# Performance work log

Measured on AMD Instinct MI355X. Metric: run time of the kernel, lower is better.

The kernel has to match this reference:

```python
import math
import jax
import jax.numpy as jnp
from jax import lax
import numpy as np

D_MODEL = 1024
BATCH = 2
SEQ = 8192
DEPTH = 2
DEC_BATCH = 16
DEC_SEQ = 4096

BRANCH_W = 512
N_BRANCH = 4
RWKV_HEADS = 8
RWKV_HD = 64
W_LORA = 64
A_LORA = 64
G_LORA = 128
DIFF_HEADS = 4
DIFF_HD = 64
DIFF_VD = 128
ROPE_DIM = DIFF_HD // 4
ROPE_THETA = 500000.0
Q_BLOCK = 128
FNET_GROUPS = 4
FNET_GD = BRANCH_W // FNET_GROUPS
POOL_GROUPS = 4
POOL_GD = BRANCH_W // POOL_GROUPS
POOL_WINDOWS = (2, 4, 8, 16)
D_FF = 2816
LN_EPS = 1e-5
LNX_EPS = 64e-5
RMS_EPS = 1e-5

RWKV_COLS = 3 * BRANCH_W + 2 * W_LORA + 2 * A_LORA + G_LORA
DIFF_COLS = 2 * DIFF_HEADS * 2 * DIFF_HD + DIFF_HEADS * DIFF_VD
FNET_COLS = BRANCH_W
POOL_COLS = BRANCH_W
GATE_COLS = N_BRANCH * D_MODEL
OFF_DIFF = RWKV_COLS
OFF_FNET = OFF_DIFF + DIFF_COLS
OFF_POOL = OFF_FNET + FNET_COLS
OFF_GATE = OFF_POOL + POOL_COLS
N_IN = OFF_GATE + GATE_COLS


def layer_norm(x, g=None, b=None, eps=LN_EPS):
    xf = x.astype(jnp.float32)
    mu = jnp.mean(xf, axis=-1, keepdims=True)
    var = jnp.mean(jnp.square(xf - mu), axis=-1, keepdims=True)
    y = (xf - mu) * lax.rsqrt(var + eps)
    if g is not None:
        y = y * g.astype(jnp.float32) + b.astype(jnp.float32)
    return y.astype(x.dtype)


def swiglu(h, w_in, w_out):
    u = h @ w_in
    a, b = jnp.split(u, 2, axis=-1)
    return (jax.nn.silu(a) * b) @ w_out


def centred_shift(t):
    tp = jnp.pad(t, ((0, 0), (1, 1), (0, 0)))
    return 0.5 * (tp[:, :-2] + tp[:, 2:])


def wkv7_scan(r, w, k, v, kk, a, reverse):
    B, S, H, N = r.shape
    tm = lambda t: jnp.swapaxes(t, 0, 1)

    def step(state, inp):
        r_t, w_t, k_t, v_t, kk_t, a_t = inp
        sa = jnp.einsum('bhvk,bhk->bhv', state, -kk_t)
        state = (state * w_t[:, :, None, :]
                 + sa[..., None] * (kk_t * a_t)[:, :, None, :]
                 + v_t[..., None] * k_t[:, :, None, :])
        y = jnp.einsum('bhvk,bhk->bhv', state, r_t)
        return state, y

    s0 = jnp.zeros((B, H, N, N), jnp.float32)
    _, ys = lax.scan(step, s0, (tm(r), tm(w), tm(k), tm(v), tm(kk), tm(a)), reverse=reverse)
    return tm(ys)


def rwkv7_mixer(p, mu, w0, w2, a0, a2, g2, k_k, k_a, r_k, lnx_g, lnx_b):
    dt = p.dtype
    B, S, _ = p.shape
    p = p.astype(jnp.float32)
    p = p + (centred_shift(p) - p) * mu
    sizes = (BRANCH_W, BRANCH_W, BRANCH_W, W_LORA, W_LORA, A_LORA, A_LORA)
    r, k, v, w1f, w1b, a1f, a1b, g1 = jnp.split(p, list(np.cumsum(sizes)), axis=-1)
    heads = lambda t: t.reshape(B, S, RWKV_HEADS, RWKV_HD)
    kk = heads(k * k_k)
    kk = kk / jnp.maximum(jnp.sqrt(jnp.sum(kk * kk, axis=-1, keepdims=True)), 1e-12)
    y = 0.0
    k_sum = 0.0
    for d, (w1, a1) in enumerate(((w1f, a1f), (w1b, a1b))):
        w_log = -jax.nn.softplus(-(w0[d] + jnp.tanh(w1) @ w2[d])) - 0.5
        decay = jnp.exp(-jnp.exp(w_log))
        a = jax.nn.sigmoid(a0[d] + a1 @ a2[d])
        k_d = k * (1.0 + (a - 1.0) * k_a)
        y = y + wkv7_scan(heads(r), heads(decay), heads(k_d), heads(v), kk, heads(a), reverse=(d == 1))
        k_sum = k_sum + k_d
    ym = jnp.mean(y, axis=-1, keepdims=True)
    yv = jnp.mean(jnp.square(y - ym), axis=-1, keepdims=True)
    y = ((y - ym) * lax.rsqrt(yv + LNX_EPS)).reshape(B, S, BRANCH_W) * lnx_g + lnx_b
    bonus = jnp.sum(heads(r * (0.5 * k_sum) * r_k), axis=-1, keepdims=True) * heads(v)
    y = y + bonus.reshape(B, S, BRANCH_W)
    g = jax.nn.sigmoid(g1) @ g2
    return (y * g).astype(dt)


def rope_tables(S):
    inv = ROPE_THETA ** (-jnp.arange(0, ROPE_DIM, 2, dtype=jnp.float32) / ROPE_DIM)
    ang = jnp.arange(S, dtype=jnp.float32)[:, None] * inv[None, :]
    return jnp.cos(ang), jnp.sin(ang)


def apply_partial_rope(x, cos, sin):
    half = ROPE_DIM // 2
    c = cos[None, :, None, None, :]
    s = sin[None, :, None, None, :]
    xr = x[..., :ROPE_DIM].astype(jnp.float32)
    x1, x2 = xr[..., :half], xr[..., half:]
    rot = jnp.concatenate([x1 * c - x2 * s, x1 * s + x2 * c], axis=-1).astype(x.dtype)
    return jnp.concatenate([rot, x[..., ROPE_DIM:]], axis=-1)


def diff_attention(p, lam, norm_g, lam_init):
    B, S, _ = p.shape
    H = DIFF_HEADS
    nq = H * 2 * DIFF_HD
    q = p[..., :nq].reshape(B, S, H, 2, DIFF_HD)
    k = p[..., nq:2 * nq].reshape(B, S, H, 2, DIFF_HD)
    v = p[..., 2 * nq:].reshape(B, S, H, DIFF_VD)
    cos, sin = rope_tables(S)
    q = apply_partial_rope(q, cos, sin)
    k = apply_partial_rope(k, cos, sin)
    q = q.transpose(0, 2, 3, 1, 4) * (DIFF_HD ** -0.5)
    k = k.transpose(0, 2, 3, 1, 4)
    v = v.transpose(0, 2, 1, 3)
    lf = lam.astype(jnp.float32)
    lam_full = jnp.exp(jnp.sum(lf[0] * lf[1])) - jnp.exp(jnp.sum(lf[2] * lf[3])) + lam_init
    nb = S // Q_BLOCK
    qb = q.reshape(B, H, 2, nb, Q_BLOCK, DIFF_HD).transpose(3, 0, 1, 2, 4, 5)

    def attend(qblk):
        s = jnp.einsum('bhjqd,bhjkd->bhjqk', qblk, k, preferred_element_type=jnp.float32)
        pr = jax.nn.softmax(s, axis=-1)
        a = pr[:, :, 0] - lam_full * pr[:, :, 1]
        return jnp.einsum('bhqk,bhkv->bhqv', a.astype(v.dtype), v)

    o = lax.map(attend, qb)
    o = o.transpose(1, 0, 3, 2, 4).reshape(B, S, H, DIFF_VD).astype(jnp.float32)
    o = o * lax.rsqrt(jnp.mean(o * o, axis=-1, keepdims=True) + RMS_EPS) * norm_g * (1.0 - lam_init)
    return o.reshape(B, S, H * DIFF_VD).astype(p.dtype)


def fourier_mixer(p):
    B, S, _ = p.shape
    xg = p.reshape(B, S, FNET_GROUPS, FNET_GD).astype(jnp.float32)
    f = jnp.fft.fftn(xg, axes=(1, 3), norm='ortho').real
    return f.reshape(B, S, FNET_COLS).astype(p.dtype)


def pool_mixer(p, scale):
    B, S, _ = p.shape
    xg = p.reshape(B, S, POOL_GROUPS, POOL_GD).astype(jnp.float32)
    cs = jnp.concatenate([jnp.zeros((B, 1, POOL_GROUPS, POOL_GD), jnp.float32), jnp.cumsum(xg, axis=1)], axis=1)
    half = jnp.array([w // 2 for w in POOL_WINDOWS], jnp.int32)[None, :]
    t = jnp.arange(S, dtype=jnp.int32)[:, None]
    lo = jnp.clip(t - half, 0, S)
    hi = jnp.clip(t + half, 0, S)
    gi = jnp.arange(POOL_GROUPS, dtype=jnp.int32)[None, :]
    win_sum = cs[:, hi, gi, :] - cs[:, lo, gi, :]
    count = (hi - lo).astype(jnp.float32)[None, :, :, None]
    pooled = win_sum / count - xg
    return (pooled.reshape(B, S, POOL_COLS) * scale).astype(p.dtype)


def encoder_layer(x, c, lam_init, ada_w, ada_b, ln_g, ln_b, ffa_w_in, ffa_w_out, ffb_w_in, ffb_w_out,
                  w_in, rwkv_mu, rwkv_w0, rwkv_w2, rwkv_a0, rwkv_a2, rwkv_g2, rwkv_kk, rwkv_ka, rwkv_rk,
                  rwkv_lnx_g, rwkv_lnx_b, diff_lam, diff_norm_g, pool_scale, w_branch, w_out):
    B, S, D = x.shape
    alpha = (2.0 * DEPTH) ** 0.25
    mod = (jax.nn.silu(c) @ ada_w + ada_b).reshape(B, 9, 1, D)

    def modulate(t, j):
        return layer_norm(t) * (1.0 + mod[:, 3 * j + 1]) + mod[:, 3 * j]

    def post(t, update, j):
        return layer_norm(alpha * t + (1.0 + mod[:, 3 * j + 2]) * update, ln_g[j], ln_b[j])

    x = post(x, 0.5 * swiglu(modulate(x, 0), ffa_w_in, ffa_w_out), 0)
    h = modulate(x, 1)
    p = h @ w_in
    y_rwkv = rwkv7_mixer(p[..., :OFF_DIFF], rwkv_mu, rwkv_w0, rwkv_w2, rwkv_a0, rwkv_a2, rwkv_g2,
                         rwkv_kk, rwkv_ka, rwkv_rk, rwkv_lnx_g, rwkv_lnx_b)
    y_diff = diff_attention(p[..., OFF_DIFF:OFF_FNET], diff_lam, diff_norm_g, lam_init)
    y_fnet = fourier_mixer(p[..., OFF_FNET:OFF_POOL])
    y_pool = pool_mixer(p[..., OFF_POOL:OFF_GATE], pool_scale)
    gates = jax.nn.sigmoid(p[..., OFF_GATE:].astype(jnp.float32)).astype(x.dtype).reshape(B, S, N_BRANCH, D)
    branches = jnp.stack([y_rwkv, y_diff, y_fnet, y_pool], axis=2)
    proj = jnp.einsum('bsnc,ncd->bsnd', branches, w_branch)
    merged = jnp.sum(gates * proj, axis=2)
    x = post(x, merged @ w_out, 1)
    x = post(x, 0.5 * swiglu(modulate(x, 2), ffb_w_in, ffb_w_out), 2)
    return x


def setup_inputs(seed: int = 0) -> dict:
    key = jax.random.key(seed)
    ks = jax.random.split(key, 32)
    f32 = jnp.float32
    nrm = lambda k, shape, s: jax.random.normal(k, shape, f32) * s
    beta = (8.0 * DEPTH) ** -0.25
    D = D_MODEL
    return {
        'x_prompt': nrm(ks[0], (BATCH, SEQ, D), 1.0),
        'x_sample': nrm(ks[1], (DEC_BATCH, DEC_SEQ, D), 1.0),
        'c_prompt': nrm(ks[2], (BATCH, D), 1.0),
        'c_sample': nrm(ks[3], (DEC_BATCH, D), 1.0),
        'ada_w': nrm(ks[4], (DEPTH, D, 9 * D), 0.1 * D ** -0.5),
        'ada_b': nrm(ks[5], (DEPTH, 9 * D), 0.01),
        'ln_g': 1.0 + nrm(ks[6], (DEPTH, 3, D), 0.05),
        'ln_b': nrm(ks[7], (DEPTH, 3, D), 0.02),
        'ffa_w_in': nrm(ks[8], (DEPTH, D, 2 * D_FF), D ** -0.5),
        'ffa_w_out': nrm(ks[9], (DEPTH, D_FF, D), beta * D_FF ** -0.5),
        'ffb_w_in': nrm(ks[10], (DEPTH, D, 2 * D_FF), D ** -0.5),
        'ffb_w_out': nrm(ks[11], (DEPTH, D_FF, D), beta * D_FF ** -0.5),
        'w_in': nrm(ks[12], (DEPTH, D, N_IN), D ** -0.5),
        'rwkv_mu': jax.random.uniform(ks[13], (DEPTH, RWKV_COLS), f32),
        'rwkv_w0': nrm(ks[14], (DEPTH, 2, BRANCH_W), 0.5),
        'rwkv_w2': nrm(ks[15], (DEPTH, 2, W_LORA, BRANCH_W), 0.5 * W_LORA ** -0.5),
        'rwkv_a0': nrm(ks[16], (DEPTH, 2, BRANCH_W), 0.3),
        'rwkv_a2': nrm(ks[17], (DEPTH, 2, A_LORA, BRANCH_W), 0.5 * A_LORA ** -0.5),
        'rwkv_g2': nrm(ks[18], (DEPTH, G_LORA, BRANCH_W), G_LORA ** -0.5),
        'rwkv_kk': 0.85 + nrm(ks[19], (DEPTH, BRANCH_W), 0.05),
        'rwkv_ka': 1.0 + nrm(ks[20], (DEPTH, BRANCH_W), 0.05),
        'rwkv_rk': nrm(ks[21], (DEPTH, BRANCH_W), 0.3),
        'rwkv_lnx_g': 1.0 + nrm(ks[22], (DEPTH, BRANCH_W), 0.05),
        'rwkv_lnx_b': nrm(ks[23], (DEPTH, BRANCH_W), 0.02),
        'diff_lam': nrm(ks[24], (DEPTH, 4, DIFF_HD), 0.1),
        'diff_norm_g': 1.0 + nrm(ks[25], (DEPTH, DIFF_VD), 0.05),
        'pool_scale': 1.0 + nrm(ks[26], (DEPTH, POOL_COLS), 0.1),
        'w_branch': nrm(ks[27], (DEPTH, N_BRANCH, BRANCH_W, D), BRANCH_W ** -0.5),
        'w_out': nrm(ks[28], (DEPTH, D, D), beta * D ** -0.5),
    }

# ... rest of the reference not shown
```

## Files before the change

### kernel.hip

```cpp
#include <hip/hip_runtime.h>
#include <hip/hip_cooperative_groups.h>
#include <cstdio>
#include <cstdint>
namespace cg = cooperative_groups;

typedef unsigned short bf16_t;
typedef _Float16 f16;
typedef short bf16x8 __attribute__((ext_vector_type(8)));
typedef float f32x4 __attribute__((ext_vector_type(4)));
typedef unsigned u32x4 __attribute__((ext_vector_type(4)));
typedef unsigned u32x2 __attribute__((ext_vector_type(2)));
typedef float f32x2 __attribute__((ext_vector_type(2)));

#ifndef ONE_LAUNCH
#define ONE_LAUNCH 1
#endif
#ifndef PROBE_MASK
#define PROBE_MASK 0
#endif

constexpr int TP = 40960;
constexpr int NPASS = 2;
constexpr int NSEQ = 9;
constexpr int MT = TP / 128;
// ... 468 lines not shown
#pragma unroll
                                for (int r = 0; r < 4; ++r) {
                                    const float invlo = r == 0 ? 1.0f : r == 1 ? 0.1939227432012558f : r == 2 ? 0.03760603070259094f : 0.007292664609849453f;
                                    const float invhi = r == 0 ? 0.0014142135623842478f : r == 1 ? 0.00027424818836152554f : r == 2 ? 5.3182957344688475e-05f : 1.0313385246263351e-05f;
                                    const float ang = (float)pos * ((fq & 1) ? invhi : invlo);
                                    const float hi = ang * 0.15915493667125702f;
                                    const float lo = __builtin_fmaf(ang, 0.15915493667125702f, -hi) + ang * 6.4206382432985265e-09f;
                                    const float rr = (hi - floorf(hi)) + lo;
                                    const float cs = __builtin_amdgcn_cosf(rr), sn = __builtin_amdgcn_sinf(rr);
                                    const float other = __shfl_xor(v[r], 32);
                                    v[r] = (fq < 2) ? (v[r] * cs - other * sn) : (other * sn + v[r] * cs);
                                }
                            }
                            bf16_t* dst = (tn < 19) ? Qb : Kb;
                            const float sc = (tn < 19) ? 0.125f * 1.44269504088896f : 1.0f;
                            u32x2 w; w.x = pack2bf(v[0] * sc, v[1] * sc); w.y = pack2bf(v[2] * sc, v[3] * sc);
                            *(u32x2*)(dst + (size_t)lt0 * 512 + ((size_t)hc * S + pos) * 64 + d) = w;
                        } else if (tn < 27) {
                            const int nv = col - 2944;
                            bf16_t* vb = Vt + (size_t)lt0 * 512 + (size_t)nv * S + pos;
                            vb[0] = f2bf(v[0]); vb[(size_t)S] = f2bf(v[1]); vb[(size_t)2 * S] = f2bf(v[2]); vb[(size_t)3 * S] = f2bf(v[3]);
                        } else if (tn < 31) {
                            const int nz = col - 3456, g = nz >> 7, cc = (nz & 127) >> 1;
                            f16x2 z0, z1; z0[0] = (f16)v[0]; z0[1] = (f16)v[1]; z1[0] = (f16)v[2]; z1[1] = (f16)v[3];
                            f16x2* zb = (f16x2*)Zc + (size_t)lt0 * 256;
                            zb[(size_t)(g * 64 + cc) * S + pos] = z0;
                            zb[(size_t)(g * 64 + cc + 1) * S + pos] = z1;
                        } else {
                            f16x4 h; h[0] = (f16)v[0]; h[1] = (f16)v[1]; h[2] = (f16)v[2]; h[3] = (f16)v[3];
                            *(f16x4*)(poolp + (size_t)lt * 512 + (col - 3968)) = h;
                        }
                    }
                    asm volatile("" ::: "memory");
                }
        }
    }
}

__device__ __forceinline__ float shiftv(const f16* __restrict__ raw, int lt, int t, int S, int col, float mu) {
    const float p = (float)raw[(size_t)lt * 1920 + col];
    const float pr = t > 0 ? (float)raw[(size_t)(lt - 1) * 1920 + col] : 0.f;
    const float nx = t < S - 1 ? (float)raw[(size_t)(lt + 1) * 1920 + col] : 0.f;
    return p + (0.5f * (pr + nx) - p) * mu;
}

typedef f16 f16x4_t __attribute__((ext_vector_type(4)));
typedef f16 f16x8_t __attribute__((ext_vector_type(8)));
__device__ __forceinline__ void lin_pool_phase(const Ctx& C, const PV& P, int layer) {
    unsigned char* R = P.ws + WS_R;
    const f16* raw = (const f16*)(R + R_RAW); bf16_t* lin = (bf16_t*)(R + R_LIN);
    const f16* poolp = (const f16*)(R + R_POOLP); bf16_t* ypool = (bf16_t*)(R + R_YB) + 3 * SZ512;
    const float* mu = P.inp(13) + (size_t)layer * 1920; const float* pscale = P.inp(26) + (size_t)layer * 512;
    const int gsz = C.nblk * NT, gid = C.bid * NT + C.tid;
    for (int e = gid; e < TP * 96; e += gsz) {
        const int lt = e / 96, c = (e % 96) * 4, col = 1536 + c;
        const int pos = pos_of(lt), S = lt < 8192 ? 8192 : 4096;
        const f16x4_t p0 = *(const f16x4_t*)(raw + (size_t)lt * 1920 + col);
        const f16x4_t pm = *(const f16x4_t*)(raw + (size_t)(pos > 0 ? lt - 1 : lt) * 1920 + col);
        const f16x4_t pp = *(const f16x4_t*)(raw + (size_t)(pos < S - 1 ? lt + 1 : lt) * 1920 + col);
        const f32x4 m4 = *(const f32x4*)(mu + col);
        const float wm = pos > 0 ? 0.5f : 0.f, wp = pos < S - 1 ? 0.5f : 0.f;
        float o[4];
#pragma unroll
        for (int r = 0; r < 4; ++r) {
            const float p = (float)p0[r];
            float v = p + (wm * (float)pm[r] + wp * (float)pp[r] - p) * m4[r];
            if (c < 128) v = 1.0f - 2.0f / (__expf(2.0f * v) + 1.0f);
            else if (c >= 256) v = sigmoidf_(v);
            o[r] = v;
        }
        u32x2 w; w.x = pack2bf(o[0], o[1]); w.y = pack2bf(o[2], o[3]);
        *(u32x2*)(lin + (size_t)lt * 384 + c) = w;
    }
    for (int e = gid; e < TP * 128; e += gsz) {
        const int lt = e >> 7, c = (e & 127) * 4, g = c >> 7, half = 1 << g;
        const int pos = pos_of(lt), S = lt < 8192 ? 8192 : 4096;
        const int lo = max(pos - half, 0), hi = min(pos + half, S);
        const f16* base = poolp + (size_t)(lt - pos) * 512 + c;
        float s0 = 0.f, s1 = 0.f, s2 = 0.f, s3 = 0.f;
#pragma unroll
        for (int o = -8; o < 8; ++o) {
            const int tt = pos + o;
            const bool in = (o >= -half) && (o < half) && tt >= 0 && tt < S;
            if (in) { const f16x4_t v = *(const f16x4_t*)(base + (size_t)tt * 512); s0 += (float)v[0]; s1 += (float)v[1]; s2 += (float)v[2]; s3 += (float)v[3]; }
        }
        const f16x4_t x = *(const f16x4_t*)(base + (size_t)pos * 512);
        const f32x4 ps = *(const f32x4*)(pscale + c);
        const float ic = 1.0f / (float)(hi - lo);
        u32x2 w; w.x = pack2bf((s0 * ic - (float)x[0]) * ps[0], (s1 * ic - (float)x[1]) * ps[1]); w.y = pack2bf((s2 * ic - (float)x[2]) * ps[2], (s3 * ic - (float)x[3]) * ps[3]);
        *(u32x2*)(ypool + (size_t)lt * 512 + c) = w;
    }
    {
        float* invn = (float*)(P.ws + WS_INVN);
        const float* k_k = P.inp(19) + (size_t)layer * 512;
        const int lane = C.tid & 63, wave = C.tid >> 6;
        for (int lt = C.bid * NWV + wave; lt < TP; lt += C.nblk * NWV) {
            const int pos = pos_of(lt), S = lt < 8192 ? 8192 : 4096;
            float ss[8];
#pragma unroll
            for (int h = 0; h < 8; ++h) {
                const int c = h * 64 + lane;
                const float k = shiftv(raw, lt, pos, S, 512 + c, mu[512 + c]) * k_k[c];
                ss[h] = k * k;
            }
#pragma unroll
            for (int h = 0; h < 8; ++h) ss[h] = wsum(ss[h]);
            if (lane < 8) {
                float sel = ss[0];
#pragma unroll
                for (int h = 1; h < 8; ++h) sel = lane == h ? ss[h] : sel;
                invn[(size_t)lt * 8 + lane] = 1.0f / fmaxf(sqrtf(sel), 1e-12f);
            }
        }
    }
}

__device__ __forceinline__ void lora_phase(const Ctx& C, const PV& P, int layer, unsigned char* smem) {
    unsigned char* R = P.ws + WS_R;
    const bf16_t* lin = (const bf16_t*)(R + R_LIN); f16* wa = (f16*)(R + R_WA); f16* gbuf = (f16*)(R + R_G);
    const bf16_t* W = wl(P, layer);
    const int lane = C.tid & 63, wave = (C.tid >> 6) & 3, wm = wave >> 1, wn = wave & 1, fr = lane & 15, fq = lane >> 4;
    for (int t2 = C.bid; t2 < 5 * MT * 2; t2 += C.nblk) {
        const int t = t2 * 2 + (C.tid >> 8);
        const int which = t / (MT * 4), tt = t % (MT * 4), tm = tt >> 2, tn = tt & 3;
        const bf16_t* Bt; int K, acol; const float* bias = nullptr; f16* dst;
        if (which < 2) { Bt = W + OW_W2T + (size_t)which * 512 * 64; K = 64; acol = which * 64; bias = P.inp(14) + (size_t)(layer * 2 + which) * 512; dst = wa + (size_t)which * SZ512; }
        else if (which < 4) { const int d = which - 2; Bt = W + OW_A2T + (size_t)d * 512 * 64; K = 64; acol = 128 + d * 64; bias = P.inp(16) + (size_t)(layer * 2 + d) * 512; dst = wa + (size_t)which * SZ512; }
        else { Bt = W + OW_G2T; K = 128; acol = 256; dst = gbuf; }
        f32x4 acc[4][4];
        gemm_core<4, true>(C, acc, lin + (size_t)tm * 128 * 384 + acol, 384, Bt + (size_t)tn * 128 * K, K, K, smem);
#pragma unroll
        for (int i = 0; i < 4; ++i) {
            const int lt = tm * 128 + wm * 64 + i * 16 + fr;
#pragma unroll
            for (int jn = 0; jn < 4; ++jn) {
                const int n = tn * 128 + wn * 64 + jn * 16 + fq * 4;
                typedef f16 f16x4 __attribute__((ext_vector_type(4)));
                f16x4 h;
#pragma unroll
                for (int r = 0; r < 4; ++r) {
                    float v = acc[i][jn][r];
                    if (which < 2) {
                        const float z = bias[n + r] + v;
                        v = __expf(-0.6065306597126334f * sigmoidf_(z));
                    } else if (which < 4) { v = sigmoidf_(bias[n + r] + v); }
                    h[r] = (f16)v;
                }
                *(f16x4*)(dst + (size_t)lt * 512 + n) = h;
            }
        }
    }
}

__device__ __forceinline__ void attn_items(const Ctx& C, const PV& P, int layer, int ctr_idx, unsigned char* smem) {
    unsigned char* R = P.ws + WS_R;
    const bf16_t* Qall = (const bf16_t*)(R + R_Q); const bf16_t* Kall = (const bf16_t*)(R + R_K); const bf16_t* Vall = (const bf16_t*)(R + R_VT);
    bf16_t* ydiff = (bf16_t*)(R + R_YB) + 1 * SZ512;
    const int tid = C.tid, lane = tid & 63, wave = tid >> 6, comp = wave & 1, rg = wave >> 1, fr = lane & 15, fq = lane >> 4;
    const float lam_init = layer == 0 ? 0.2f : (0.8f - 0.6f * 0.7408182206817179f);
    float lam_full;
    {
        const float* lm = P.inp(24) + (size_t)layer * 256;
        float s1 = 0.f, s2 = 0.f;
        for (int i = 0; i < 64; ++i) { s1 += lm[i] * lm[64 + i]; s2 += lm[128 + i] * lm[192 + i]; }
        lam_full = expf(s1) - expf(s2) + lam_init;
    }
    const float* normg = P.inp(25) + (size_t)layer * 128;
    unsigned* ctr = (unsigned*)(P.ws + WS_CTR) + ctr_idx;
    volatile unsigned* bc = (volatile unsigned*)(smem + 131088);
    for (;;) {
        __syncthreads();
        if (tid == 0) *bc = atomicAdd(ctr, 1u);
        __syncthreads();
        const int item = (int)*bc;
        if (item >= 1280) break;
        int sq, h, qb;
        if (item < 256) { sq = 0; h = item >> 6; qb = item & 63; } else { const int i2 = item - 256; sq = 1 + (i2 >> 7); h = (i2 >> 5) & 3; qb = i2 & 31; }
        const int lt0 = seqbase_of(sq), S = seqlen_of(sq);
        const bf16_t* Qb = Qall + (size_t)lt0 * 512; const bf16_t* Kb = Kall + (size_t)lt0 * 512; const bf16_t* Vb = Vall + (size_t)lt0 * 512 + (size_t)h * 128 * S;
        const int q0 = qb * 128 + rg * 32;
        bf16x8 bq[2][2];
#pragma unroll
        for (int qs = 0; qs < 2; ++qs)
#pragma unroll
            for (int ks = 0; ks < 2; ++ks) bq[qs][ks] = *(const bf16x8*)(Qb + ((size_t)(h * 2 + comp) * S + q0 + qs * 16 + fr) * 64 + ks * 32 + fq * 8);
        float m_run[2] = {-1e30f, -1e30f}, l_run[2] = {0.f, 0.f};
        f32x4 O[8][2];
#pragma unroll
        for (int a = 0; a < 8; ++a) { O[a][0] = (f32x4){0.f, 0.f, 0.f, 0.f}; O[a][1] = (f32x4){0.f, 0.f, 0.f, 0.f}; }
        u32x4 rk[2], rv[2];
        const int lrow = tid >> 3, lkc = (tid & 7) * 8;
#pragma unroll
        for (int i = 0; i < 2; ++i) {
            const int row = lrow + 64 * i, cm = row >> 6, key = row & 63;
            rk[i] = *(const u32x4*)(Kb + ((size_t)(h * 2 + cm) * S + key) * 64 + lkc);
            rv[i] = *(const u32x4*)(Vb + (size_t)row * S + lkc);
        }
        for (int kt0 = 0; kt0 < S; kt0 += 64) {
            __syncthreads();
#pragma unroll
            for (int i = 0; i < 2; ++i) {
                const int row = lrow + 64 * i;
                *(u32x4*)(smem + row * 144 + lkc * 2) = rk[i];
                *(u32x4*)(smem + 18432 + row * 144 + lkc * 2) = rv[i];
            }
            __syncthreads();
            if (kt0 + 64 < S) {
#pragma unroll
                for (int i = 0; i < 2; ++i) {
                    const int row = lrow + 64 * i, cm = row >> 6, key = row & 63;
                    rk[i] = *(const u32x4*)(Kb + ((size_t)(h * 2 + cm) * S + kt0 + 64 + key) * 64 + lkc);
                    rv[i] = *(const u32x4*)(Vb + (size_t)row * S + kt0 + 64 + lkc);
                }
            }
            f32x4 st[4][2];
#pragma unroll
            for (int t = 0; t < 4; ++t) {
                st[t][0] = (f32x4){0.f, 0.f, 0.f, 0.f}; st[t][1] = (f32x4){0.f, 0.f, 0.f, 0.f};
#pragma unroll
                for (int ks = 0; ks < 2; ++ks) {
                    const bf16x8 kf = *(const bf16x8*)(smem + (comp * 64 + t * 16 + fr) * 144 + (ks * 32 + fq * 8) * 2);
                    st[t][0] = __builtin_amdgcn_mfma_f32_16x16x32_bf16(kf, bq[0][ks], st[t][0], 0, 0, 0);
                    st[t][1] = __builtin_amdgcn_mfma_f32_16x16x32_bf16(kf, bq[1][ks], st[t][1], 0, 0, 0);
                }
            }
            bf16x8 pb[2][2];
#pragma unroll
            for (int qs = 0; qs < 2; ++qs) {
                float mx = -1e30f;
#pragma unroll
                for (int t = 0; t < 4; ++t)
#pragma unroll
                    for (int r = 0; r < 4; ++r) mx = fmaxf(mx, st[t][qs][r]);
                mx = fmaxf(mx, __shfl_xor(mx, 16)); mx = fmaxf(mx, __shfl_xor(mx, 32));
                const float mnew = fmaxf(m_run[qs], mx);
                const float alpha = __builtin_amdgcn_exp2f(m_run[qs] - mnew);
                m_run[qs] = mnew;
                float ls = 0.f;
                float pv[4][4];
#pragma unroll
                for (int t = 0; t < 4; ++t)
#pragma unroll
                    for (int r = 0; r < 4; ++r) { pv[t][r] = __builtin_amdgcn_exp2f(st[t][qs][r] - mnew); ls += pv[t][r]; }
                l_run[qs] = l_run[qs] * alpha + ls;
                if (__builtin_amdgcn_ballot_w64(alpha != 1.0f) != 0ull) {
#pragma unroll
                    for (int a = 0; a < 8; ++a) O[a][qs] = O[a][qs] * alpha;
                }
#pragma unroll
                for (int u = 0; u < 2; ++u) {
                    union { bf16x8 v; unsigned w[4]; } pk;
                    pk.w[0] = pack2bf(pv[2 * u][0], pv[2 * u][1]); pk.w[1] = pack2bf(pv[2 * u][2], pv[2 * u][3]);
                    pk.w[2] = pack2bf(pv[2 * u + 1][0], pv[2 * u + 1][1]); pk.w[3] = pack2bf(pv[2 * u + 1][2], pv[2 * u + 1][3]);
                    pb[qs][u] = pk.v;
                }
            }
#pragma unroll
            for (int u = 0; u < 2; ++u)
#pragma unroll
                for (int a = 0; a < 8; ++a) {
                    union { bf16x8 v; uint2 h[2]; } vf;
                    vf.h[0] = *(const uint2*)(smem + 18432 + (a * 16 + fr) * 144 + (u * 32 + fq * 4) * 2);
                    vf.h[1] = *(const uint2*)(smem + 18432 + (a * 16 + fr) * 144 + (u * 32 + 16 + fq * 4) * 2);
                    O[a][0] = __builtin_amdgcn_mfma_f32_16x16x32_bf16(vf.v, pb[0][u], O[a][0], 0, 0, 0);
                    O[a][1] = __builtin_amdgcn_mfma_f32_16x16x32_bf16(vf.v, pb[1][u], O[a][1], 0, 0, 0);
                }
        }
#pragma unroll
        for (int qs = 0; qs < 2; ++qs) {
            float l = l_run[qs]; l += __shfl_xor(l, 16); l += __shfl_xor(l, 32);
            const float inv = 1.0f / l;
#pragma unroll
            for (int a = 0; a < 8; ++a) O[a][qs] = O[a][qs] * inv;
        }
        __syncthreads();
        float* Ox = (float*)smem;
        if (comp == 1) {
#pragma unroll
            for (int qs = 0; qs < 2; ++qs)
#pragma unroll
                for (int a = 0; a < 8; ++a)
#pragma unroll
                    for (int r = 0; r < 4; ++r) Ox[(rg * 128 + a * 16 + fq * 4 + r) * 32 + qs * 16 + fr] = O[a][qs][r];
        }
        __syncthreads();
        if (comp == 0) {
#pragma unroll
            for (int qs = 0; qs < 2; ++qs) {
                float ss = 0.f;
#pragma unroll
                for (int a = 0; a < 8; ++a)
#pragma unroll
                    for (int r = 0; r < 4; ++r) {
                        const float o = O[a][qs][r] - lam_full * Ox[(rg * 128 + a * 16 + fq * 4 + r) * 32 + qs * 16 + fr];
                        O[a][qs][r] = o; ss += o * o;
                    }
                ss += __shfl_xor(ss, 16); ss += __shfl_xor(ss, 32);
                const float sc = rsqrtf(ss * (1.0f / 128.0f) + 1e-5f) * (1.0f - lam_init);
                const int lt = lt0 + q0 + qs * 16 + fr;
#pragma unroll
                for (int a = 0; a < 8; ++a) {
                    const int dv = a * 16 + fq * 4;
                    const float4 g = *(const float4*)(normg + dv);
                    uint2 w; w.x = pack2bf(O[a][qs][0] * sc * g.x, O[a][qs][1] * sc * g.y); w.y = pack2bf(O[a][qs][2] * sc * g.z, O[a][qs][3] * sc * g.w);
                    *(uint2*)(ydiff + (size_t)lt * 512 + h * 128 + dv) = w;
                }
            }
        }
    }
    __syncthreads();
}

__device__ __forceinline__ void fft_items(const Ctx& C, const PV& P, unsigned char* smem) {
    unsigned char* R = P.ws + WS_R;
    typedef f16 f16x2 __attribute__((ext_vector_type(2)));
    const f16x2* Zall = (const f16x2*)(R + R_ZC);
    bf16_t* yf = (bf16_t*)(R + R_YB) + 2 * SZ512;
    const float2* tw = (const float2*)(P.ws + WS_TW);
    float2* sm = (float2*)smem;
    const int tid = C.tid;
// ... 117 lines not shown
#pragma unroll
                    for (int u = 0; u < KT / 4; ++u)
#pragma unroll
                        for (int a5 = 0; a5 < 5; ++a5) nx[a5][u] = vp0[(i + 1) * 16 + a5 * CH * 16 + u];
                    nvv = vbuf[(i + 1) * 64 + row];
                }
                f32x2 acc2 = s[0] * kk2[0];
#pragma unroll
                for (int j = 1; j < KT / 2; ++j) acc2 = __builtin_elementwise_fma(s[j], kk2[j], acc2);
                float sa = acc2[0] + acc2[1];
                sa += dppf<0xB1>(sa); sa += dppf<0x4E>(sa); sa += dppf<0x141>(sa);
                if (TPR == 16) sa += dppf<0x140>(sa);
                sa = -sa;
                const f32x2 sa2 = (f32x2){sa, sa}, vv2 = (f32x2){vv, vv};
                f32x2 y2 = (f32x2){0.f, 0.f};
#pragma unroll
                for (int j = 0; j < KT / 2; ++j) {
                    s[j] = __builtin_elementwise_fma(s[j], w2[j], __builtin_elementwise_fma(sa2, b2[j], vv2 * kd2[j]));
                    y2 = __builtin_elementwise_fma(s[j], r2[j], y2);
                }
                float y = y2[0] + y2[1];
                y += dppf<0xB1>(y); y += dppf<0x4E>(y);
                yv[i] = y;
            }
            if ((q & 3) == 0) {
#pragma unroll
                for (int i = 0; i < CH; ++i) ybuf[i * 128 + row * YP + (q >> 2)] = yv[i];
            }
        }
        if (cix + 1 < nch) stage((cix + 1) * CH, smem + ((cix + 1) & 1) * 32768);
        __syncthreads();
        {
            const float* ybuf = (const float*)(buf + 24576);
#pragma unroll
            for (int j = 0; j < NV; ++j) {
                const int i = (ROWS == 32) ? (tid >> 5) : ((tid >> 6) + 8 * j), rr = vr, tstep = cix * CH + i, t = d == 0 ? tstep : S - 1 - tstep;
                float y = 0.f;
#pragma unroll
                for (int p = 0; p < YP; ++p) y += ybuf[i * 128 + rr * YP + p];
                ydst[(size_t)(lt0 + t) * 512 + h * 64 + row0 + rr] = (f16)y;
            }
        }
    }
    __syncthreads();
}

__device__ __forceinline__ void finish_phase(const Ctx& C, const PV& P, int layer) {
    unsigned char* R = P.ws + WS_R;
    const f16* raw = (const f16*)(R + R_RAW); const f16* wa = (const f16*)(R + R_WA); const f16* gbuf = (const f16*)(R + R_G); const f16* yfb = (const f16*)(R + R_YFB);
    bf16_t* yr = (bf16_t*)(R + R_YB);
    const float* mu = P.inp(13) + (size_t)layer * 1920; const float* k_a = P.inp(20) + (size_t)layer * 512; const float* r_k = P.inp(21) + (size_t)layer * 512;
    const float* lg = P.inp(22) + (size_t)layer * 512; const float* lb = P.inp(23) + (size_t)layer * 512;
    const int lane = C.tid & 63, wave = C.tid >> 6, c = lane * 8;
    for (int lt = C.bid * NWV + wave; lt < TP; lt += C.nblk * NWV) {
        const int pos = pos_of(lt), S = lt < 8192 ? 8192 : 4096;
        const size_t rm = (size_t)(pos > 0 ? lt - 1 : lt) * 1920, r0 = (size_t)lt * 1920, rp = (size_t)(pos < S - 1 ? lt + 1 : lt) * 1920;
        const float wm = pos > 0 ? 0.5f : 0.f, wp = pos < S - 1 ? 0.5f : 0.f;
        const f16x8_t rA = *(const f16x8_t*)(raw + rm + c), rB = *(const f16x8_t*)(raw + r0 + c), rC = *(const f16x8_t*)(raw + rp + c);
        const f16x8_t kA = *(const f16x8_t*)(raw + rm + 512 + c), kB = *(const f16x8_t*)(raw + r0 + 512 + c), kC = *(const f16x8_t*)(raw + rp + 512 + c);
        const f16x8_t vA = *(const f16x8_t*)(raw + rm + 1024 + c), vB = *(const f16x8_t*)(raw + r0 + 1024 + c), vC = *(const f16x8_t*)(raw + rp + 1024 + c);
        const f16x8_t af = *(const f16x8_t*)(wa + 2 * SZ512 + (size_t)lt * 512 + c), ab = *(const f16x8_t*)(wa + 3 * SZ512 + (size_t)lt * 512 + c);
        const f16x8_t gg = *(const f16x8_t*)(gbuf + (size_t)lt * 512 + c);
        const f16x8_t yF = *(const f16x8_t*)(yfb + (size_t)lt * 512 + c), yB = *(const f16x8_t*)(yfb + SZ512 + (size_t)lt * 512 + c);
        float y[8], vv[8], bsum = 0.f, ysum = 0.f;
#pragma unroll
        for (int j = 0; j < 8; ++j) {
            const float r_ = (float)rB[j], k_ = (float)kB[j], v_ = (float)vB[j];
            const float r = r_ + (wm * (float)rA[j] + wp * (float)rC[j] - r_) * mu[c + j];
            const float k = k_ + (wm * (float)kA[j] + wp * (float)kC[j] - k_) * mu[512 + c + j];
            vv[j] = v_ + (wm * (float)vA[j] + wp * (float)vC[j] - v_) * mu[1024 + c + j];
            const float ka = k_a[c + j];
            const float ksum = k * (1.f + ((float)af[j] - 1.f) * ka) + k * (1.f + ((float)ab[j] - 1.f) * ka);
            bsum += r * (0.5f * ksum) * r_k[c + j];
            y[j] = (float)yF[j] + (float)yB[j]; ysum += y[j];
        }
        const float ym = red8(ysum) * (1.0f / 64.0f);
        float q = 0.f;
#pragma unroll
        for (int j = 0; j < 8; ++j) { const float dy = y[j] - ym; q += dy * dy; }
        const float rs = rsqrtf(red8(q) * (1.0f / 64.0f) + 64e-5f);
        const float bonus = red8(bsum);
        float o[8];
#pragma unroll
        for (int j = 0; j < 8; ++j) o[j] = ((y[j] - ym) * rs * lg[c + j] + lb[c + j] + bonus * vv[j]) * (float)gg[j];
        u32x4 w; w.x = pack2bf(o[0], o[1]); w.y = pack2bf(o[2], o[3]); w.z = pack2bf(o[4], o[5]); w.w = pack2bf(o[6], o[7]);
        *(u32x4*)(yr + (size_t)lt * 512 + c) = w;
    }
}

__device__ __forceinline__ void gates_phase(const Ctx& C, const PV& P, int layer) {
    const bf16_t* hmod = (const bf16_t*)(P.ws + WS_HMOD);
    const bf16_t* Wt = wl(P, layer) + OW_WIN + (size_t)4480 * 1024;
    bf16_t* gates = (bf16_t*)(P.ws + WS_R + R_GATES);
    int pm, pn;
    for (int it = 0; tile_order(it, C.nblk, C.bid, TP / 256, 16, pm, pn); ++it) {
        f32x4 acc[2][2][4][2];
        gemm256(C, acc, hmod, Wt, 1024, pm * 256, pn * 256);
        int z2 = 0; asm volatile("" : "+s"(z2));
        const int tid2 = tid_now(C.wave_s, z2), lane = tid2 & 63, wid = tid2 >> 6, wr = wid >> 2, wc = wid & 3, fr = lane & 15, fq = lane >> 4;
#pragma unroll
        for (int ai = 0; ai < 2; ++ai)
#pragma unroll
            for (int m = 0; m < 4; ++m) {
                const int lt = pm * 256 + ai * 128 + wr * 64 + m * 16 + fr;
#pragma unroll
                for (int bj = 0; bj < 2; ++bj)
#pragma unroll
                    for (int n = 0; n < 2; ++n) {
                        const int col = pn * 256 + bj * 128 + wc * 32 + n * 16 + fq * 4;
                        const f32x4 v = acc[ai][bj][m][n];
                        u32x2 w; w.x = pack2bf(sigmoidf_(v[0]), sigmoidf_(v[1])); w.y = pack2bf(sigmoidf_(v[2]), sigmoidf_(v[3]));
                        *(u32x2*)(gates + (size_t)lt * 4096 + col) = w;
                    }
            }
    }
}
__device__ __forceinline__ void branch_phase(const Ctx& C, const PV& P, int layer) {
    unsigned char* R = P.ws + WS_R;
    const bf16_t* yb = (const bf16_t*)(R + R_YB); const bf16_t* gates = (const bf16_t*)(R + R_GATES);
    float* m32 = (float*)(R + R_M32); bf16_t* merged = (bf16_t*)(R + R_MERGED);
    const bf16_t* W = wl(P, layer) + OW_WBR;
    int pm, pn;
    for (int it = 0; tile_order(it, C.nblk, C.bid, TP / 256, 4, pm, pn); ++it) {
        for (int nb = 0; nb < 4; ++nb) {
            f32x4 acc[2][2][4][2];
            gemm256(C, acc, yb + (size_t)nb * SZ512, W + (size_t)nb * 1024 * 512, 512, pm * 256, pn * 256);
            int z2 = 0; asm volatile("" : "+s"(z2));
            const int tid2 = tid_now(C.wave_s, z2), lane = tid2 & 63, wid = tid2 >> 6, wr = wid >> 2, wc = wid & 3, fr = lane & 15, fq = lane >> 4;
#pragma unroll
            for (int ai = 0; ai < 2; ++ai)
#pragma unroll
                for (int m = 0; m < 4; ++m) {
                    const int lt = pm * 256 + ai * 128 + wr * 64 + m * 16 + fr;
#pragma unroll
                    for (int bj = 0; bj < 2; ++bj)
#pragma unroll
                        for (int n = 0; n < 2; ++n) {
                            const int col = pn * 256 + bj * 128 + wc * 32 + n * 16 + fq * 4;
                            const u32x2 gw = *(const u32x2*)(gates + (size_t)lt * 4096 + nb * 1024 + col);
// ... 162 lines not shown
```

Baseline: 22.99 ms.

## Double-buffer and wave-specialize diff-attention loop; batch loads in elementwise phases

The attention kernel now double-buffers the K/V shared-memory tiles and splits waves into two groups. One group computes scores and softmax (H1) on the current tile while the other runs the P·V MFMAs (H2) on the previous tile, so the two stages overlap across iterations. The lin/pool and RWKV output elementwise loops are also unrolled by two, with all global loads issued before any compute to raise memory-level parallelism. This costs double the LDS footprint and more registers, which may lower occupancy.

```diff
diff --git a/kernel.hip b/kernel.hip
--- a/kernel.hip
+++ b/kernel.hip
@@ -544,43 +544,63 @@
     const f16* poolp = (const f16*)(R + R_POOLP); bf16_t* ypool = (bf16_t*)(R + R_YB) + 3 * SZ512;
     const float* mu = P.inp(13) + (size_t)layer * 1920; const float* pscale = P.inp(26) + (size_t)layer * 512;
     const int gsz = C.nblk * NT, gid = C.bid * NT + C.tid;
-    for (int e = gid; e < TP * 96; e += gsz) {
-        const int lt = e / 96, c = (e % 96) * 4, col = 1536 + c;
-        const int pos = pos_of(lt), S = lt < 8192 ? 8192 : 4096;
-        const f16x4_t p0 = *(const f16x4_t*)(raw + (size_t)lt * 1920 + col);
-        const f16x4_t pm = *(const f16x4_t*)(raw + (size_t)(pos > 0 ? lt - 1 : lt) * 1920 + col);
-        const f16x4_t pp = *(const f16x4_t*)(raw + (size_t)(pos < S - 1 ? lt + 1 : lt) * 1920 + col);
-        const f32x4 m4 = *(const f32x4*)(mu + col);
-        const float wm = pos > 0 ? 0.5f : 0.f, wp = pos < S - 1 ? 0.5f : 0.f;
-        float o[4];
-#pragma unroll
-        for (int r = 0; r < 4; ++r) {
-            const float p = (float)p0[r];
-            float v = p + (wm * (float)pm[r] + wp * (float)pp[r] - p) * m4[r];
-            if (c < 128) v = 1.0f - 2.0f / (__expf(2.0f * v) + 1.0f);
-            else if (c >= 256) v = sigmoidf_(v);
-            o[r] = v;
-        }
-        u32x2 w; w.x = pack2bf(o[0], o[1]); w.y = pack2bf(o[2], o[3]);
-        *(u32x2*)(lin + (size_t)lt * 384 + c) = w;
-    }
-    for (int e = gid; e < TP * 128; e += gsz) {
-        const int lt = e >> 7, c = (e & 127) * 4, g = c >> 7, half = 1 << g;
-        const int pos = pos_of(lt), S = lt < 8192 ? 8192 : 4096;
-        const int lo = max(pos - half, 0), hi = min(pos + half, S);
-        const f16* base = poolp + (size_t)(lt - pos) * 512 + c;
-        float s0 = 0.f, s1 = 0.f, s2 = 0.f, s3 = 0.f;
-#pragma unroll
-        for (int o = -8; o < 8; ++o) {
-            const int tt = pos + o;
-            const bool in = (o >= -half) && (o < half) && tt >= 0 && tt < S;
-            if (in) { const f16x4_t v = *(const f16x4_t*)(base + (size_t)tt * 512); s0 += (float)v[0]; s1 += (float)v[1]; s2 += (float)v[2]; s3 += (float)v[3]; }
-        }
-        const f16x4_t x = *(const f16x4_t*)(base + (size_t)pos * 512);
-        const f32x4 ps = *(const f32x4*)(pscale + c);
-        const float ic = 1.0f / (float)(hi - lo);
-        u32x2 w; w.x = pack2bf((s0 * ic - (float)x[0]) * ps[0], (s1 * ic - (float)x[1]) * ps[1]); w.y = pack2bf((s2 * ic - (float)x[2]) * ps[2], (s3 * ic - (float)x[3]) * ps[3]);
-        *(u32x2*)(ypool + (size_t)lt * 512 + c) = w;
+    for (int e0 = gid; e0 < TP * 96; e0 += 2 * gsz) {
+        f16x4_t p0[2], pm[2], pp[2]; f32x4 m4[2]; int lt_[2], c_[2]; float wm_[2], wp_[2]; bool ok[2];
+#pragma unroll
+        for (int u = 0; u < 2; ++u) {
+            const int e1 = e0 + u * gsz; ok[u] = e1 < TP * 96; const int e = ok[u] ? e1 : e0;
+            const int lt = e / 96, c = (e % 96) * 4, col = 1536 + c;
+            const int pos = pos_of(lt), S = lt < 8192 ? 8192 : 4096;
+            lt_[u] = lt; c_[u] = c; wm_[u] = pos > 0 ? 0.5f : 0.f; wp_[u] = pos < S - 1 ? 0.5f : 0.f;
+            p0[u] = *(const f16x4_t*)(raw + (size_t)lt * 1920 + col);
+            pm[u] = *(const f16x4_t*)(raw + (size_t)(pos > 0 ? lt - 1 : lt) * 1920 + col);
+            pp[u] = *(const f16x4_t*)(raw + (size_t)(pos < S - 1 ? lt + 1 : lt) * 1920 + col);
+            m4[u] = *(const f32x4*)(mu + col);
+        }
+#pragma unroll
+        for (int u = 0; u < 2; ++u) {
+            float o[4];
+#pragma unroll
+            for (int r = 0; r < 4; ++r) {
+                const float p = (float)p0[u][r];
+                float v = p + (wm_[u] * (float)pm[u][r] + wp_[u] * (float)pp[u][r] - p) * m4[u][r];
+                if (c_[u] < 128) v = 1.0f - 2.0f / (__expf(2.0f * v) + 1.0f);
+                else if (c_[u] >= 256) v = sigmoidf_(v);
+                o[r] = v;
+            }
+            u32x2 w; w.x = pack2bf(o[0], o[1]); w.y = pack2bf(o[2], o[3]);
+            if (ok[u]) *(u32x2*)(lin + (size_t)lt_[u] * 384 + c_[u]) = w;
+        }
+    }
+    for (int e0 = gid; e0 < TP * 128; e0 += 2 * gsz) {
+        f16x4_t tv[2][16], xv[2]; int lt_[2], c_[2], cnt_[2]; bool ok[2];
+#pragma unroll
+        for (int u = 0; u < 2; ++u) {
+            const int e1 = e0 + u * gsz; ok[u] = e1 < TP * 128; const int e = ok[u] ? e1 : e0;
+            const int lt = e >> 7, c = (e & 127) * 4, g = c >> 7, half = 1 << g;
+            const int pos = pos_of(lt), S = lt < 8192 ? 8192 : 4096;
+            const int lo = max(pos - half, 0), hi = min(pos + half, S);
+            lt_[u] = lt; c_[u] = c; cnt_[u] = hi - lo;
+            const f16* base = poolp + (size_t)(lt - pos) * 512 + c;
+#pragma unroll
+            for (int o = -8; o < 8; ++o) {
+                const int tt = pos + o;
+                const bool in = (o >= -half) && (o < half) && tt >= 0 && tt < S;
+                f16x4_t z; z[0] = (f16)0.f; z[1] = (f16)0.f; z[2] = (f16)0.f; z[3] = (f16)0.f;
+                tv[u][o + 8] = in ? *(const f16x4_t*)(base + (size_t)tt * 512) : z;
+            }
+            xv[u] = *(const f16x4_t*)(base + (size_t)pos * 512);
+        }
+#pragma unroll
+        for (int u = 0; u < 2; ++u) {
+            float s0 = 0.f, s1 = 0.f, s2 = 0.f, s3 = 0.f;
+#pragma unroll
+            for (int o = 0; o < 16; ++o) { s0 += (float)tv[u][o][0]; s1 += (float)tv[u][o][1]; s2 += (float)tv[u][o][2]; s3 += (float)tv[u][o][3]; }
+            const f32x4 ps = *(const f32x4*)(pscale + c_[u]);
+            const float ic = 1.0f / (float)cnt_[u];
+            u32x2 w; w.x = pack2bf((s0 * ic - (float)xv[u][0]) * ps[0], (s1 * ic - (float)xv[u][1]) * ps[1]); w.y = pack2bf((s2 * ic - (float)xv[u][2]) * ps[2], (s3 * ic - (float)xv[u][3]) * ps[3]);
+            if (ok[u]) *(u32x2*)(ypool + (size_t)lt_[u] * 512 + c_[u]) = w;
+        }
     }
     {
         float* invn = (float*)(P.ws + WS_INVN);
@@ -682,41 +702,37 @@
         for (int a = 0; a < 8; ++a) { O[a][0] = (f32x4){0.f, 0.f, 0.f, 0.f}; O[a][1] = (f32x4){0.f, 0.f, 0.f, 0.f}; }
         u32x4 rk[2], rv[2];
         const int lrow = tid >> 3, lkc = (tid & 7) * 8;
-#pragma unroll
-        for (int i = 0; i < 2; ++i) {
-            const int row = lrow + 64 * i, cm = row >> 6, key = row & 63;
-            rk[i] = *(const u32x4*)(Kb + ((size_t)(h * 2 + cm) * S + key) * 64 + lkc);
-            rv[i] = *(const u32x4*)(Vb + (size_t)row * S + lkc);
-        }
-        for (int kt0 = 0; kt0 < S; kt0 += 64) {
-            __syncthreads();
+        auto gload = [&](int kt0) {
+#pragma unroll
+            for (int i = 0; i < 2; ++i) {
+                const int row = lrow + 64 * i, cm = row >> 6, key = row & 63;
+                rk[i] = *(const u32x4*)(Kb + ((size_t)(h * 2 + cm) * S + kt0 + key) * 64 + lkc);
+                rv[i] = *(const u32x4*)(Vb + (size_t)row * S + kt0 + lkc);
+            }
+        };
+        auto lstore = [&](int b) {
+            unsigned char* sb = smem + b * 36864;
 #pragma unroll
             for (int i = 0; i < 2; ++i) {
                 const int row = lrow + 64 * i;
-                *(u32x4*)(smem + row * 144 + lkc * 2) = rk[i];
-                *(u32x4*)(smem + 18432 + row * 144 + lkc * 2) = rv[i];
-            }
-            __syncthreads();
-            if (kt0 + 64 < S) {
-#pragma unroll
-                for (int i = 0; i < 2; ++i) {
-                    const int row = lrow + 64 * i, cm = row >> 6, key = row & 63;
-                    rk[i] = *(const u32x4*)(Kb + ((size_t)(h * 2 + cm) * S + kt0 + 64 + key) * 64 + lkc);
-                    rv[i] = *(const u32x4*)(Vb + (size_t)row * S + kt0 + 64 + lkc);
-                }
-            }
+                *(u32x4*)(sb + row * 144 + lkc * 2) = rk[i];
+                *(u32x4*)(sb + 18432 + row * 144 + lkc * 2) = rv[i];
+            }
+        };
+        bf16x8 pb[2][2];
+        auto H1 = [&](int b) {
+            const unsigned char* sb = smem + b * 36864;
             f32x4 st[4][2];
 #pragma unroll
             for (int t = 0; t < 4; ++t) {
                 st[t][0] = (f32x4){0.f, 0.f, 0.f, 0.f}; st[t][1] = (f32x4){0.f, 0.f, 0.f, 0.f};
 #pragma unroll
                 for (int ks = 0; ks < 2; ++ks) {
-                    const bf16x8 kf = *(const bf16x8*)(smem + (comp * 64 + t * 16 + fr) * 144 + (ks * 32 + fq * 8) * 2);
+                    const bf16x8 kf = *(const bf16x8*)(sb + (comp * 64 + t * 16 + fr) * 144 + (ks * 32 + fq * 8) * 2);
                     st[t][0] = __builtin_amdgcn_mfma_f32_16x16x32_bf16(kf, bq[0][ks], st[t][0], 0, 0, 0);
                     st[t][1] = __builtin_amdgcn_mfma_f32_16x16x32_bf16(kf, bq[1][ks], st[t][1], 0, 0, 0);
                 }
             }
-            bf16x8 pb[2][2];
 #pragma unroll
             for (int qs = 0; qs < 2; ++qs) {
                 float mx = -1e30f;
@@ -747,17 +763,33 @@
                     pb[qs][u] = pk.v;
                 }
             }
+        };
+        auto H2 = [&](int b) {
+            const unsigned char* sb = smem + b * 36864 + 18432;
 #pragma unroll
             for (int u = 0; u < 2; ++u)
 #pragma unroll
                 for (int a = 0; a < 8; ++a) {
-                    union { bf16x8 v; uint2 h[2]; } vf;
-                    vf.h[0] = *(const uint2*)(smem + 18432 + (a * 16 + fr) * 144 + (u * 32 + fq * 4) * 2);
-                    vf.h[1] = *(const uint2*)(smem + 18432 + (a * 16 + fr) * 144 + (u * 32 + 16 + fq * 4) * 2);
+                    union { bf16x8 v; u32x2 h[2]; } vf;
+                    vf.h[0] = *(const u32x2*)(sb + (a * 16 + fr) * 144 + (u * 32 + fq * 4) * 2);
+                    vf.h[1] = *(const u32x2*)(sb + (a * 16 + fr) * 144 + (u * 32 + 16 + fq * 4) * 2);
                     O[a][0] = __builtin_amdgcn_mfma_f32_16x16x32_bf16(vf.v, pb[0][u], O[a][0], 0, 0, 0);
                     O[a][1] = __builtin_amdgcn_mfma_f32_16x16x32_bf16(vf.v, pb[1][u], O[a][1], 0, 0, 0);
                 }
-        }
+        };
+        const int grp = wave >> 2, T = S >> 6;
+        gload(0);
+        lstore(0);
+        __syncthreads();
+        for (int t = 0; t < T; ++t) {
+            if (t + 1 < T) gload((t + 1) * 64);
+            if (grp == 0) H1(t & 1); else if (t > 0) H2((t - 1) & 1);
+            __syncthreads();
+            if (t + 1 < T) lstore((t + 1) & 1);
+            if (grp == 0) H2(t & 1); else H1(t & 1);
+            __syncthreads();
+        }
+        if (grp == 1) H2((T - 1) & 1);
 #pragma unroll
         for (int qs = 0; qs < 2; ++qs) {
             float l = l_run[qs]; l += __shfl_xor(l, 16); l += __shfl_xor(l, 32);
@@ -981,39 +1013,48 @@
     const float* mu = P.inp(13) + (size_t)layer * 1920; const float* k_a = P.inp(20) + (size_t)layer * 512; const float* r_k = P.inp(21) + (size_t)layer * 512;
     const float* lg = P.inp(22) + (size_t)layer * 512; const float* lb = P.inp(23) + (size_t)layer * 512;
     const int lane = C.tid & 63, wave = C.tid >> 6, c = lane * 8;
-    for (int lt = C.bid * NWV + wave; lt < TP; lt += C.nblk * NWV) {
-        const int pos = pos_of(lt), S = lt < 8192 ? 8192 : 4096;
-        const size_t rm = (size_t)(pos > 0 ? lt - 1 : lt) * 1920, r0 = (size_t)lt * 1920, rp = (size_t)(pos < S - 1 ? lt + 1 : lt) * 1920;
-        const float wm = pos > 0 ? 0.5f : 0.f, wp = pos < S - 1 ? 0.5f : 0.f;
-        const f16x8_t rA = *(const f16x8_t*)(raw + rm + c), rB = *(const f16x8_t*)(raw + r0 + c), rC = *(const f16x8_t*)(raw + rp + c);
-        const f16x8_t kA = *(const f16x8_t*)(raw + rm + 512 + c), kB = *(const f16x8_t*)(raw + r0 + 512 + c), kC = *(const f16x8_t*)(raw + rp + 512 + c);
-        const f16x8_t vA = *(const f16x8_t*)(raw + rm + 1024 + c), vB = *(const f16x8_t*)(raw + r0 + 1024 + c), vC = *(const f16x8_t*)(raw + rp + 1024 + c);
-        const f16x8_t af = *(const f16x8_t*)(wa + 2 * SZ512 + (size_t)lt * 512 + c), ab = *(const f16x8_t*)(wa + 3 * SZ512 + (size_t)lt * 512 + c);
-        const f16x8_t gg = *(const f16x8_t*)(gbuf + (size_t)lt * 512 + c);
-        const f16x8_t yF = *(const f16x8_t*)(yfb + (size_t)lt * 512 + c), yB = *(const f16x8_t*)(yfb + SZ512 + (size_t)lt * 512 + c);
-        float y[8], vv[8], bsum = 0.f, ysum = 0.f;
-#pragma unroll
-        for (int j = 0; j < 8; ++j) {
-            const float r_ = (float)rB[j], k_ = (float)kB[j], v_ = (float)vB[j];
-            const float r = r_ + (wm * (float)rA[j] + wp * (float)rC[j] - r_) * mu[c + j];
-            const float k = k_ + (wm * (float)kA[j] + wp * (float)kC[j] - k_) * mu[512 + c + j];
-            vv[j] = v_ + (wm * (float)vA[j] + wp * (float)vC[j] - v_) * mu[1024 + c + j];
-            const float ka = k_a[c + j];
-            const float ksum = k * (1.f + ((float)af[j] - 1.f) * ka) + k * (1.f + ((float)ab[j] - 1.f) * ka);
-            bsum += r * (0.5f * ksum) * r_k[c + j];
-            y[j] = (float)yF[j] + (float)yB[j]; ysum += y[j];
-        }
-        const float ym = red8(ysum) * (1.0f / 64.0f);
-        float q = 0.f;
-#pragma unroll
-        for (int j = 0; j < 8; ++j) { const float dy = y[j] - ym; q += dy * dy; }
-        const float rs = rsqrtf(red8(q) * (1.0f / 64.0f) + 64e-5f);
-        const float bonus = red8(bsum);
-        float o[8];
-#pragma unroll
-        for (int j = 0; j < 8; ++j) o[j] = ((y[j] - ym) * rs * lg[c + j] + lb[c + j] + bonus * vv[j]) * (float)gg[j];
-        u32x4 w; w.x = pack2bf(o[0], o[1]); w.y = pack2bf(o[2], o[3]); w.z = pack2bf(o[4], o[5]); w.w = pack2bf(o[6], o[7]);
-        *(u32x4*)(yr + (size_t)lt * 512 + c) = w;
+    const int nw = C.nblk * NWV;
+    for (int ltb = C.bid * NWV + wave; ltb < TP; ltb += 2 * nw) {
+        f16x8_t rA[2], rB[2], rC[2], kA[2], kB[2], kC[2], vA[2], vB[2], vC[2], af[2], ab[2], gg[2], yF[2], yB[2]; float wm_[2], wp_[2]; bool ok[2];
+#pragma unroll
+        for (int u = 0; u < 2; ++u) {
+            const int lt1 = ltb + u * nw; ok[u] = lt1 < TP; const int lt = ok[u] ? lt1 : ltb;
+            const int pos = pos_of(lt), S = lt < 8192 ? 8192 : 4096;
+            const size_t rm = (size_t)(pos > 0 ? lt - 1 : lt) * 1920, r0 = (size_t)lt * 1920, rp = (size_t)(pos < S - 1 ? lt + 1 : lt) * 1920;
+            wm_[u] = pos > 0 ? 0.5f : 0.f; wp_[u] = pos < S - 1 ? 0.5f : 0.f;
+            rA[u] = *(const f16x8_t*)(raw + rm + c); rB[u] = *(const f16x8_t*)(raw + r0 + c); rC[u] = *(const f16x8_t*)(raw + rp + c);
+            kA[u] = *(const f16x8_t*)(raw + rm + 512 + c); kB[u] = *(const f16x8_t*)(raw + r0 + 512 + c); kC[u] = *(const f16x8_t*)(raw + rp + 512 + c);
+            vA[u] = *(const f16x8_t*)(raw + rm + 1024 + c); vB[u] = *(const f16x8_t*)(raw + r0 + 1024 + c); vC[u] = *(const f16x8_t*)(raw + rp + 1024 + c);
+            af[u] = *(const f16x8_t*)(wa + 2 * SZ512 + (size_t)lt * 512 + c); ab[u] = *(const f16x8_t*)(wa + 3 * SZ512 + (size_t)lt * 512 + c);
+            gg[u] = *(const f16x8_t*)(gbuf + (size_t)lt * 512 + c);
+            yF[u] = *(const f16x8_t*)(yfb + (size_t)lt * 512 + c); yB[u] = *(const f16x8_t*)(yfb + SZ512 + (size_t)lt * 512 + c);
+        }
+#pragma unroll
+        for (int u = 0; u < 2; ++u) {
+            float y[8], vv[8], bsum = 0.f, ysum = 0.f;
+#pragma unroll
+            for (int j = 0; j < 8; ++j) {
+                const float r_ = (float)rB[u][j], k_ = (float)kB[u][j], v_ = (float)vB[u][j];
+                const float r = r_ + (wm_[u] * (float)rA[u][j] + wp_[u] * (float)rC[u][j] - r_) * mu[c + j];
+                const float k = k_ + (wm_[u] * (float)kA[u][j] + wp_[u] * (float)kC[u][j] - k_) * mu[512 + c + j];
+                vv[j] = v_ + (wm_[u] * (float)vA[u][j] + wp_[u] * (float)vC[u][j] - v_) * mu[1024 + c + j];
+                const float ka = k_a[c + j];
+                const float ksum = k * (1.f + ((float)af[u][j] - 1.f) * ka) + k * (1.f + ((float)ab[u][j] - 1.f) * ka);
+                bsum += r * (0.5f * ksum) * r_k[c + j];
+                y[j] = (float)yF[u][j] + (float)yB[u][j]; ysum += y[j];
+            }
+            const float ym = red8(ysum) * (1.0f / 64.0f);
+            float q = 0.f;
+#pragma unroll
+            for (int j = 0; j < 8; ++j) { const float dy = y[j] - ym; q += dy * dy; }
+            const float rs = rsqrtf(red8(q) * (1.0f / 64.0f) + 64e-5f);
+            const float bonus = red8(bsum);
+            float o[8];
+#pragma unroll
+            for (int j = 0; j < 8; ++j) o[j] = ((y[j] - ym) * rs * lg[c + j] + lb[c + j] + bonus * vv[j]) * (float)gg[u][j];
+            u32x4 w; w.x = pack2bf(o[0], o[1]); w.y = pack2bf(o[2], o[3]); w.z = pack2bf(o[4], o[5]); w.w = pack2bf(o[6], o[7]);
+            if (ok[u]) *(u32x4*)(yr + (size_t)(ltb + u * nw) * 512 + c) = w;
+        }
     }
 }
 
```

Result: faster. 22.35 ms (-2.8%).
